# Optimization experiments

Hardware: AMD Instinct MI355X
Metric: run time of the kernel (lower is better)

## Reference

```python
import math
import jax
import jax.numpy as jnp
from jax import lax

D_MODEL = 1024
BATCH = 2
SEQ = 16384
DEPTH = 2

GRID_W = 64
CTX_LEN = 256
N_MOD = 9
D_FF = 2816
RMS_EPS = 1e-6
LN_EPS = 1e-5
F32 = jnp.float32
NEG_INF = -1e30

GLA_HEADS = 4
GLA_DK = 32
GLA_DV = 64
GLA_RANK = 16
GLA_GATE_TAU = 16.0
GLA_CHUNK = 64

NA_HEADS = 4
NA_DIM = 64
NA_ROWS = 8
NA_COLS = 16

DIFF_HEADS = 4
DIFF_DK = 32
DIFF_DV = 64
Q_BLOCK = 128
ROPE_BASE = 10000.0

CONV_CH = 256
CONV_K = 31

D_MIX = GLA_HEADS * GLA_DV + NA_HEADS * NA_DIM + DIFF_HEADS * DIFF_DV + CONV_CH
PROJ_SIZES = (GLA_HEADS * GLA_DK, GLA_HEADS * GLA_DK, GLA_HEADS * GLA_DV, GLA_HEADS * GLA_DV, GLA_RANK, GLA_RANK,
              NA_HEADS * NA_DIM, NA_HEADS * NA_DIM, NA_HEADS * NA_DIM,
              DIFF_HEADS * 2 * DIFF_DK, DIFF_HEADS * 2 * DIFF_DK, DIFF_HEADS * DIFF_DV,
              2 * CONV_CH)
D_PROJ = sum(PROJ_SIZES)


def rms_norm(x, w):
    xf = x.astype(F32)
    y = xf * lax.rsqrt(jnp.mean(xf * xf, axis=-1, keepdims=True) + RMS_EPS)
    return (y * w.astype(F32)).astype(x.dtype)


def layer_norm(x, g, b):
    xf = x.astype(F32)
    mu = jnp.mean(xf, axis=-1, keepdims=True)
    xc = xf - mu
    var = jnp.mean(xc * xc, axis=-1, keepdims=True)
    return (xc * lax.rsqrt(var + LN_EPS) * g.astype(F32) + b.astype(F32)).astype(x.dtype)


def modulate(x, shift, scale):
    return x * (1.0 + scale) + shift


def swiglu(h, w13, w2):
    a, u = jnp.split(h @ w13, 2, axis=-1)
    return (jax.nn.silu(a) * u) @ w2


def split_projection(z):
    offsets, acc = [], 0
    for s in PROJ_SIZES[:-1]:
        acc += s
        offsets.append(acc)
    return jnp.split(z, offsets, axis=-1)


def axial_rope_tables(seq, dim):
    t = jnp.arange(seq)
    row = (t // GRID_W).astype(F32)
    col = (t % GRID_W).astype(F32)
    half = dim // 2
    inv = 1.0 / (ROPE_BASE ** (jnp.arange(0, half, 2, dtype=F32) / half))
    ang_r = row[:, None] * inv
    ang_c = col[:, None] * inv
    ang = jnp.concatenate([ang_r, ang_r, ang_c, ang_c], axis=-1)
    return jnp.cos(ang), jnp.sin(ang)


def apply_rope(x, cos, sin):
    half = x.shape[-1] // 2

    def rot(u):
        u1, u2 = jnp.split(u, 2, axis=-1)
        return jnp.concatenate([-u2, u1], axis=-1)

    rotated = jnp.concatenate([rot(x[..., :half]), rot(x[..., half:])], axis=-1)
    cos = cos[None, :, None, :].astype(x.dtype)
    sin = sin[None, :, None, :].astype(x.dtype)
    return x * cos + rotated * sin


def softmax_attention(q, k, v):
    s = jnp.einsum('bqhd,bkhd->bhqk', q, k).astype(F32) * (q.shape[-1] ** -0.5)
    p = jax.nn.softmax(s, axis=-1).astype(v.dtype)
    return jnp.einsum('bhqk,bkhd->bqhd', p, v)


def gla_chunked(q, k, v, lg, s0):
    b_, l_, h_, dk = q.shape
    dv = v.shape[-1]
    n = l_ // GLA_CHUNK
    q, k, lg = [t.reshape(b_, n, GLA_CHUNK, h_, dk) for t in (q, k, lg)]
    v = v.reshape(b_, n, GLA_CHUNK, h_, dv)
    bcum = jnp.cumsum(lg, axis=2)
    blast = bcum[:, :, -1]
    q_in = q * jnp.exp(bcum)
    k_in = k * jnp.exp(-bcum)
    causal = jnp.tril(jnp.ones((GLA_CHUNK, GLA_CHUNK), dtype=bool))
    a = jnp.where(causal, jnp.einsum('bnihd,bnjhd->bnhij', q_in, k_in), 0.0)
    o_intra = jnp.einsum('bnhij,bnjhv->bnihv', a, v)
    k_out = k * jnp.exp(blast[:, :, None] - bcum)
    u = jnp.einsum('bnjhd,bnjhv->bnhdv', k_out, v)
    decay = jnp.exp(blast)

    def step(s, inp):
        dc, uc = inp
        return dc[..., None] * s + uc, s

    s_fin, s_prev = lax.scan(step, s0, (jnp.moveaxis(decay, 1, 0), jnp.moveaxis(u, 1, 0)))
    s_prev = jnp.moveaxis(s_prev, 0, 1)
    o_inter = jnp.einsum('bnihd,bnhdv->bnihv', q_in, s_prev)
    return (o_intra + o_inter).reshape(b_, l_, h_, dv), s_fin


def gla_final_state(k, v, lg):
    bcum = jnp.cumsum(lg, axis=1)
    kk = k * jnp.exp(bcum[:, -1:] - bcum)
    return jnp.einsum('blhd,blhv->bhdv', kk, v)


def gla_output(o, g, norm_w):
    b_, l_ = o.shape[:2]
    return rms_norm(o, norm_w).reshape(b_, l_, GLA_HEADS * GLA_DV) * jax.nn.silu(g)


def gla_group(px, pc, wa_f, ba_f, wa_b, ba_b, norm_w, ctx_out):
    def prep(p):
        q, k, v, g, a_f, a_b = p
        b_, l_ = q.shape[:2]
        q = q.reshape(b_, l_, GLA_HEADS, GLA_DK) * (GLA_DK ** -0.5)
        k = k.reshape(b_, l_, GLA_HEADS, GLA_DK)
        v = v.reshape(b_, l_, GLA_HEADS, GLA_DV)
        lg_f = (jax.nn.log_sigmoid(a_f @ wa_f + ba_f) / GLA_GATE_TAU).reshape(b_, l_, GLA_HEADS, GLA_DK)
        lg_b = (jax.nn.log_sigmoid(a_b @ wa_b + ba_b) / GLA_GATE_TAU).reshape(b_, l_, GLA_HEADS, GLA_DK)
        return q, k, v, g, lg_f, lg_b

    def flip(t):
        return jnp.flip(t, axis=1)

    qx, kx, vx, gx, fx, bx = prep(px)
    qc, kc, vc, gc, fc, bc = prep(pc)
    if ctx_out:
        zero = jnp.zeros((qc.shape[0], GLA_HEADS, GLA_DK, GLA_DV), qc.dtype)
        oc_f, sc_f = gla_chunked(qc, kc, vc, fc, zero)
        oc_b, sc_b = gla_chunked(flip(qc), flip(kc), flip(vc), flip(bc), zero)
        oc = gla_output(oc_f + flip(oc_b), gc, norm_w)
    else:
        sc_f = gla_final_state(kc, vc, fc)
        sc_b = gla_final_state(flip(kc), flip(vc), flip(bc))
        oc = None
    ox_f, _ = gla_chunked(qx, kx, vx, fx, sc_f)
    ox_b, _ = gla_chunked(flip(qx), flip(kx), flip(vx), flip(bx), sc_b)
    return gla_output(ox_f + flip(ox_b), gx, norm_w), oc


def neighborhood_attention(q, k, v, kc, vc, rpb, rows):
    b_, l_, h_, d = q.shape
    wr = min(NA_ROWS, rows)
    r = jnp.arange(rows)
    row_start = jnp.clip(r - wr // 2, 0, rows - wr)
    row_idx = row_start[:, None] + jnp.arange(wr)
    qg = q.reshape(b_, rows, GRID_W, h_, d) * (d ** -0.5)
    kg = k.reshape(b_, rows, GRID_W, h_, d)[:, row_idx]
    vg = v.reshape(b_, rows, GRID_W, h_, d)[:, row_idx]
    col = jnp.arange(GRID_W)
    col_start = jnp.clip(col - NA_COLS // 2, 0, GRID_W - NA_COLS)
    in_win = (col[None, :] >= col_start[:, None]) & (col[None, :] < col_start[:, None] + NA_COLS)
    row_off = row_idx - r[:, None] + (NA_ROWS - 1)
    col_off = jnp.clip(col[None, :] - col[:, None] + (NA_COLS - 1), 0, 2 * NA_COLS - 2)
    bias = rpb[:, row_off][..., col_off]
    bias = jnp.transpose(bias, (1, 0, 3, 2, 4)).astype(F32)
    s_win = jnp.einsum('brqhd,brikhd->brhqik', qg, kg).astype(F32) + bias
    s_win = jnp.where(in_win[:, None, :], s_win, NEG_INF)
    s_ctx = jnp.einsum('brqhd,bchd->brhqc', qg, kc).astype(F32)
    nwin = wr * GRID_W
    s = jnp.concatenate([s_win.reshape(b_, rows, h_, GRID_W, nwin), s_ctx], axis=-1)
    p = jax.nn.softmax(s, axis=-1).astype(v.dtype)
    p_win = p[..., :nwin].reshape(b_, rows, h_, GRID_W, wr, GRID_W)
    out = (jnp.einsum('brhqik,brikhd->brqhd', p_win, vg)
           + jnp.einsum('brhqc,bchd->brqhd', p[..., nwin:], vc))
    return out.reshape(b_, l_, h_ * d)


def na_group(px, pc, rpb, rows, ctx_out):
    def heads(p):
        b_, l_ = p[0].shape[:2]
        return [t.reshape(b_, l_, NA_HEADS, NA_DIM) for t in p]

    q, k, v = heads(px)
    qc, kc, vc = heads(pc)
    ox = neighborhood_attention(q, k, v, kc, vc, rpb, rows)
    if not ctx_out:
        return ox, None
    oc = softmax_attention(qc, kc, vc)
    return ox, oc.reshape(oc.shape[0], oc.shape[1], NA_HEADS * NA_DIM)


def diff_softmax_pair(q1, q2, k1, k2, v, lam):
    scale = DIFF_DK ** -0.5
    s1 = jnp.einsum('bqhd,bkhd->bhqk', q1, k1).astype(F32) * scale
    s2 = jnp.einsum('bqhd,bkhd->bhqk', q2, k2).astype(F32) * scale
    p = jax.nn.softmax(s1, axis=-1) - lam * jax.nn.softmax(s2, axis=-1)
    return jnp.einsum('bhqk,bkhd->bqhd', p.astype(v.dtype), v)


def diff_output(o, norm_w, lambda_init):
    b_, l_ = o.shape[:2]
    return (rms_norm(o, norm_w) * (1.0 - lambda_init)).reshape(b_, l_, DIFF_HEADS * DIFF_DV)


def diff_group(px, pc, lq1, lk1, lq2, lk2, norm_w, lambda_init, cos, sin, ctx_out):
    def heads(p):
        q, k, v = p
        b_, l_ = q.shape[:2]
        q = q.reshape(b_, l_, DIFF_HEADS, 2, DIFF_DK)
        k = k.reshape(b_, l_, DIFF_HEADS, 2, DIFF_DK)
        return q[..., 0, :], q[..., 1, :], k[..., 0, :], k[..., 1, :], v.reshape(b_, l_, DIFF_HEADS, DIFF_DV)

    q1, q2, k1, k2, v = heads(px)
    q1, q2, k1, k2 = [apply_rope(t, cos, sin) for t in (q1, q2, k1, k2)]
    q1c, q2c, k1c, k2c, vc = heads(pc)
    lam = (jnp.exp(jnp.sum(lq1.astype(F32) * lk1.astype(F32)))
           - jnp.exp(jnp.sum(lq2.astype(F32) * lk2.astype(F32))) + lambda_init)
    k1a = jnp.concatenate([k1c, k1], axis=1)
    k2a = jnp.concatenate([k2c, k2], axis=1)
    va = jnp.concatenate([vc, v], axis=1)
    b_, l_ = q1.shape[:2]
    nb = l_ // Q_BLOCK

    def blocks(t):
        return jnp.swapaxes(t.reshape(b_, nb, Q_BLOCK, DIFF_HEADS, DIFF_DK), 0, 1)

    o = lax.map(lambda qs: diff_softmax_pair(qs[0], qs[1], k1a, k2a, va, lam), (blocks(q1), blocks(q2)))
    o = jnp.swapaxes(o, 0, 1).reshape(b_, l_, DIFF_HEADS, DIFF_DV)
    ox = diff_output(o, norm_w, lambda_init)
    if not ctx_out:
        return ox, None
    return ox, diff_output(diff_softmax_pair(q1c, q2c, k1c, k2c, vc, lam), norm_w, lambda_init)


def conformer_conv(z, dw, dw_b, ln_g, ln_b, pw, pw_b):
    a, gte = jnp.split(z, 2, axis=-1)
    u = a * jax.nn.sigmoid(gte)
    u = lax.conv_general_dilated(u, dw[:, None, :], window_strides=(1,),
                                 padding=[(CONV_K // 2, CONV_K // 2)],
                                 dimension_numbers=('NWC', 'WIO', 'NWC'),
                                 feature_group_count=CONV_CH) + dw_b
# ... rest of the reference not shown
```

## Files before the change

kernel.hip:

```cpp
#include <hip/hip_runtime.h>
#include <hip/hip_cooperative_groups.h>
#include <cstdio>
#include <cstdint>
namespace cg = cooperative_groups;
#define MK_PER_PHASE 0
namespace pg8 {
#define PG8_LAS __attribute__((address_space(3)))
typedef unsigned short bf16_t;
typedef short bf16x8 __attribute__((ext_vector_type(8)));
typedef float f32x4 __attribute__((ext_vector_type(4)));
typedef unsigned u32x4 __attribute__((ext_vector_type(4)));
constexpr int BM = 256, BK = 64, HALF = 128, HTB = HALF * BK * 2  , STAGE_BYTES = 8 * HTB, NXCD = 8, WGM = 8;

__host__ __device__ __forceinline__ int lds_byte(int r, int c) { const int st = (r >> 4) * 2 + (c >> 5), rr = r & 15, cc = c & 31, ob = rr * 64 + cc * 2; return st * 1024 + (ob ^ (((ob >> 9) & 1) << 5)); }
__host__ __device__ __forceinline__ void stage_rc(int b, int& R, int& C) { const int st = b / 1024, sb = b % 1024, swz = sb ^ (((sb >> 9) & 1) << 5); R = (st >> 1) * 16 + swz / 64; C = (st & 1) * 32 + (swz % 64) / 2; }
__host__ __device__ __forceinline__ int perm32(int rho) { const int n = rho >> 4, i = rho & 15; return 8 * (i >> 2) + 4 * n + (i & 3); }

struct Unit { int pm, pn; };
struct Gemm { const bf16_t* A; const bf16_t* Bt; int M, N, K; };

struct StaticOrder {
    int nM, nN, nwg, G, c;
    __host__ __device__ void init(int M, int N, int G_, int c_) { nM = M / BM; nN = N / BM; nwg = nM * nN; G = G_; c = c_; }
    __host__ __device__ bool next(int i, Unit& u) const {
// ... 646 lines not shown
                    p[jj] = (dir == 0 ? (j0 <= i) : (j0 >= i)) ? a0[jj] : 0.f;
                    p[4 + jj] = (dir == 0 ? (j1 <= i) : (j1 >= i)) ? a1[jj] : 0.f;
                }
                u32x4 w; w.x = pk2(p[0], p[1]); w.y = pk2(p[2], p[3]); w.z = pk2(p[4], p[5]); w.w = pk2(p[6], p[7]);
                pf[qb] = __builtin_bit_cast(bf16x8, w);
            }
#pragma unroll
            for (int dvb = 0; dvb < 4; ++dvb) {
                const u16* vp = VT + (dvb * 16 + fr) * 64 + (2 * ip) * 16 + fq * 4;
                const s16x4 lo = *(const s16x4*)vp, hi = *(const s16x4*)(vp + 16);
                const bf16x8 vf = __builtin_shufflevector(lo, hi, 0, 1, 2, 3, 4, 5, 6, 7);
#pragma unroll
                for (int qb = 0; qb < 4; ++qb) O[qb][dvb] = __builtin_amdgcn_mfma_f32_16x16x32_bf16(vf, pf[qb], O[qb][dvb], 0, 0, 0);
            }
        }
    }
    const float* gnw = a.in[I_GNORM] + layer * 64;
    u16* MIX = (u16*)(a.ws + WS_A);
#pragma unroll
    for (int qb = 0; qb < 4; ++qb) {
        float ss = 0.f;
#pragma unroll
        for (int dvb = 0; dvb < 4; ++dvb)
#pragma unroll
            for (int jj = 0; jj < 4; ++jj) ss += O[qb][dvb][jj] * O[qb][dvb][jj];
        ss += __shfl_xor(ss, 16); ss += __shfl_xor(ss, 32);
        const float r = rsqrtf(ss * (1.0f / 64.0f) + 1e-6f);
        const int row = row_of(b, c, qb * 16 + fr);
#pragma unroll
        for (int dvb = 0; dvb < 4; ++dvb) {
            const int v0 = dvb * 16 + fq * 4;
            const s16x4 g4 = *(const s16x4*)(P + (size_t)row * DPROJ + C_GG + h * 64 + v0);
            const f32x4 nw = *(const f32x4*)(gnw + v0);
            float o[4];
#pragma unroll
            for (int jj = 0; jj < 4; ++jj) o[jj] = O[qb][dvb][jj] * r * nw[jj] * silu_f(bf2f((u16)g4[jj]));
            u32x2 w; w.x = pk2(o[0], o[1]); w.y = pk2(o[2], o[3]);
            *(u32x2*)(MIX + (size_t)row * D + h * 64 + v0) = w;
        }
    }
    WAVE_SYNC();
}

__device__ __forceinline__ void conv_unit(const Args& a, int layer, int unit, uchar* lds, const bf16x8 (&wf)[2][8]) {
    int tid = threadIdx.x; asm volatile("" : "+v"(tid)); const int lane = tid & 63, wave = tid >> 6, fr = lane & 15, fq = lane >> 4;
    int t0, L, rowbase;
    if (unit < 1024) { const int b = unit >> 9; t0 = (unit & 511) * 32; L = SEQ; rowbase = b * SEQ; }
    else { const int uu = unit - 1024, b = uu >> 3; t0 = (uu & 7) * 32; L = CTXL; rowbase = MX + b * CTXL; }
    const u16* P = (const u16*)(a.ws + WS_X);
    float* Ub = (float*)lds;
    float* Y = (float*)(lds + 65536);
    u16* Z = (u16*)(lds + 98304);
    for (int i = tid; i < 62 * 64; i += 512) {
        const int p = i >> 6, c4 = (i & 63) * 4, t = t0 - 15 + p;
        f32x4 u = (f32x4){0.f, 0.f, 0.f, 0.f};
        if (t >= 0 && t < L) {
            const u16* pr = P + (size_t)(rowbase + t) * DPROJ;
            const s16x4 av = *(const s16x4*)(pr + C_CA + c4), gv = *(const s16x4*)(pr + C_CG + c4);
#pragma unroll
            for (int e = 0; e < 4; ++e) { const float g = bf2f((u16)gv[e]); u[e] = bf2f((u16)av[e]) / (1.0f + __expf(-g)); }
        }
        *(f32x4*)(Ub + p * 256 + c4) = u;
    }
    __syncthreads();
    {
        const int c = tid & 255, th = tid >> 8;
        const float* dw = a.in[I_CDW] + (size_t)layer * 31 * 256 + c;
        float w[31];
#pragma unroll
        for (int k = 0; k < 31; ++k) w[k] = dw[k * 256];
        const float bias = a.in[I_CDWB][layer * 256 + c];
        float uw[46];
#pragma unroll
        for (int i = 0; i < 46; ++i) uw[i] = Ub[(th * 16 + i) * 256 + c];
#pragma unroll
        for (int tt = 0; tt < 16; ++tt) {
            float acc = bias;
#pragma unroll
            for (int k = 0; k < 31; ++k) acc += w[k] * uw[tt + k];
            Y[(th * 16 + tt) * 256 + c] = acc;
        }
    }
    __syncthreads();
    {
        const f32x4 g4 = *(const f32x4*)(a.in[I_CLNG] + layer * 256 + lane * 4), b4 = *(const f32x4*)(a.in[I_CLNB] + layer * 256 + lane * 4);
#pragma unroll
        for (int q = 0; q < 4; ++q) {
            const int t = wave * 4 + q;
            const f32x4 v = *(const f32x4*)(Y + t * 256 + lane * 4);
            const float mu = wave_sum((v.x + v.y) + (v.z + v.w)) * (1.0f / 256.0f);
            const f32x4 dlt = v - mu;
            const float var = wave_sum((dlt.x * dlt.x + dlt.y * dlt.y) + (dlt.z * dlt.z + dlt.w * dlt.w)) * (1.0f / 256.0f);
            const float rs = rsqrtf(var + 1e-5f);
            float z[4];
#pragma unroll
            for (int e = 0; e < 4; ++e) z[e] = silu_f(dlt[e] * rs * g4[e] + b4[e]);
            u32x2 w; w.x = pk2(z[0], z[1]); w.y = pk2(z[2], z[3]);
            *(u32x2*)(Z + t * 264 + lane * 4) = w;
        }
    }
    __syncthreads();
    {
        f32x4 acc[2][2];
#pragma unroll
        for (int i = 0; i < 2; ++i)
#pragma unroll
            for (int j = 0; j < 2; ++j) acc[i][j] = (f32x4){0.f, 0.f, 0.f, 0.f};
#pragma unroll
        for (int ks = 0; ks < 8; ++ks) {
            bf16x8 zf[2];
#pragma unroll
            for (int tb = 0; tb < 2; ++tb) zf[tb] = *(const bf16x8*)(Z + (tb * 16 + fr) * 264 + ks * 32 + fq * 8);
#pragma unroll
            for (int nbi = 0; nbi < 2; ++nbi)
#pragma unroll
                for (int tb = 0; tb < 2; ++tb) acc[nbi][tb] = __builtin_amdgcn_mfma_f32_16x16x32_bf16(wf[nbi][ks], zf[tb], acc[nbi][tb], 0, 0, 0);
        }
        u16* MIX = (u16*)(a.ws + WS_A);
#pragma unroll
        for (int nbi = 0; nbi < 2; ++nbi) {
            const int n0 = (wave * 2 + nbi) * 16 + fq * 4;
            const f32x4 pb = *(const f32x4*)(a.in[I_CPWB] + layer * 256 + n0);
#pragma unroll
            for (int tb = 0; tb < 2; ++tb) {
                const int row = rowbase + t0 + tb * 16 + fr;
                u32x2 w; w.x = pk2(acc[nbi][tb][0] + pb[0], acc[nbi][tb][1] + pb[1]); w.y = pk2(acc[nbi][tb][2] + pb[2], acc[nbi][tb][3] + pb[3]);
                *(u32x2*)(MIX + (size_t)row * D + 768 + n0) = w;
            }
        }
    }
    __syncthreads();
}

typedef float f32x2_t __attribute__((ext_vector_type(2)));
typedef __bf16 bf16x2_t __attribute__((ext_vector_type(2)));
__device__ __forceinline__ unsigned cvtpk_s(float lo, float hi) { f32x2_t v = {lo, hi}; bf16x2_t b = __builtin_convertvector(v, bf16x2_t); return __builtin_bit_cast(unsigned, b); }
__device__ __forceinline__ bf16x8 pack8(const f32x4& p0, const f32x4& p1) {
    u32x4 w; w.x = cvtpk_s(p0[0], p0[1]); w.y = cvtpk_s(p0[2], p0[3]); w.z = cvtpk_s(p1[0], p1[1]); w.w = cvtpk_s(p1[2], p1[3]);
    return __builtin_bit_cast(bf16x8, w);
}
__device__ __forceinline__ bf16x8 load_scaled8(const u16* p, float sc, float& n2) {
    const bf16x8 raw = *(const bf16x8*)p; bf16x8 o;
#pragma unroll
    for (int i = 0; i < 8; ++i) { const u16 r = f2bf(bf2f((u16)raw[i]) * sc); const float f = bf2f(r); n2 += f * f; o[i] = (short)r; }
    return o;
}

__device__ __forceinline__ void diff_unit(const Args& a, int layer, int b, int h, int q0row, int ntiles, uchar* lds) {
    int tid = threadIdx.x; asm volatile("" : "+v"(tid)); const int lane = tid & 63, wave = tid >> 6, fr = lane & 15, fq = lane >> 4;
    const u16* P = (const u16*)(a.ws + WS_X);
    const u16* VTD = (const u16*)(a.ws + WS_VTD) + (size_t)(b * 4 + h) * 64 * NKEY;
    const unsigned* ctl = (const unsigned*)(a.ws + WS_CTL) + layer * 64;
    u16* Ks = (u16*)lds;
    u16* Vs = (u16*)(lds + 2 * 64 * 72 * 2);
    const float C2 = 0.17677669529663687f * LOG2E;
    bf16x8 qf[2][2]; float negb[2][2];
#pragma unroll
    for (int qb = 0; qb < 2; ++qb)
#pragma unroll
        for (int s = 0; s < 2; ++s) {
            const int row = q0row + wave * 32 + qb * 16 + fr; float n2 = 0.f;
            qf[qb][s] = load_scaled8(P + (size_t)row * DPROJ + C_DQ + h * 64 + s * 32 + fq * 8, C2, n2);
            n2 += __shfl_xor(n2, 16); n2 += __shfl_xor(n2, 32);
            const float km = __uint_as_float(ctl[(b * 4 + h) * 2 + s]);
            negb[qb][s] = -sqrtf(n2 * km);
        }
    f32x4 O[2][2][4], Ls[2][2];
    const bf16x8 ones = (bf16x8){(short)0x3F80, (short)0x3F80, (short)0x3F80, (short)0x3F80, (short)0x3F80, (short)0x3F80, (short)0x3F80, (short)0x3F80};
#pragma unroll
    for (int qb = 0; qb < 2; ++qb)
#pragma unroll
        for (int s = 0; s < 2; ++s) { Ls[qb][s] = (f32x4){0.f, 0.f, 0.f, 0.f};
#pragma unroll
            for (int dvb = 0; dvb < 4; ++dvb) O[qb][s][dvb] = (f32x4){0.f, 0.f, 0.f, 0.f}; }
    const int sr = tid >> 3, pc = tid & 7;
    auto kaddr = [&](int t) -> const u16* { const int krow = (t < 4) ? (MX + b * CTXL + t * 64 + sr) : (b * SEQ + (t - 4) * 64 + sr); return P + (size_t)krow * DPROJ + C_DK + h * 64 + pc * 8; };
    auto vaddr = [&](int t) -> const u16* { return VTD + (size_t)sr * NKEY + t * 64 + pc * 8; };
    auto compute_tile = [&](const u16* Kb, const u16* Vb) {
        f32x4 S0[2][2], S1[2][2];
        bf16x8 pfr[2][2];
        bf16x8 vfr[4];
#define DIFF_QK(g) do { const int i_ = (g) >> 1, s_ = (g) & 1; \
            const bf16x8 kf0 = *(const bf16x8*)(Kb + ((2 * i_) * 16 + fr) * 72 + s_ * 32 + fq * 8), kf1 = *(const bf16x8*)(Kb + ((2 * i_ + 1) * 16 + fr) * 72 + s_ * 32 + fq * 8); \
            _Pragma("unroll") for (int qb = 0; qb < 2; ++qb) { const float nb = negb[qb][s_]; const f32x4 c0 = (f32x4){nb, nb, nb, nb}; \
                S0[(g) & 1][qb] = __builtin_amdgcn_mfma_f32_16x16x32_bf16(kf0, qf[qb][s_], c0, 0, 0, 0); \
                S1[(g) & 1][qb] = __builtin_amdgcn_mfma_f32_16x16x32_bf16(kf1, qf[qb][s_], c0, 0, 0, 0); } } while (0)
#define DIFF_EXP(g) do { _Pragma("unroll") for (int qb = 0; qb < 2; ++qb) { f32x4 e0, e1; \
                _Pragma("unroll") for (int j = 0; j < 4; ++j) { e0[j] = __builtin_amdgcn_exp2f(S0[(g) & 1][qb][j]); e1[j] = __builtin_amdgcn_exp2f(S1[(g) & 1][qb][j]); } \
                pfr[(g) & 1][qb] = pack8(e0, e1); } } while (0)
#define DIFF_VLOAD(i_) do { _Pragma("unroll") for (int dvb = 0; dvb < 4; ++dvb) { const u16* vp = Vb + (dvb * 16 + fr) * 72 + (2 * (i_)) * 16 + fq * 4; \
                const s16x4 lo = *(const s16x4*)vp, hi = *(const s16x4*)(vp + 16); vfr[dvb] = __builtin_shufflevector(lo, hi, 0, 1, 2, 3, 4, 5, 6, 7); } } while (0)
#define DIFF_PV(g) do { const int s_ = (g) & 1; \
            _Pragma("unroll") for (int qb = 0; qb < 2; ++qb) Ls[qb][s_] = __builtin_amdgcn_mfma_f32_16x16x32_bf16(ones, pfr[(g) & 1][qb], Ls[qb][s_], 0, 0, 0); \
            _Pragma("unroll") for (int dvb = 0; dvb < 4; ++dvb) _Pragma("unroll") for (int qb = 0; qb < 2; ++qb) \
                O[qb][s_][dvb] = __builtin_amdgcn_mfma_f32_16x16x32_bf16(vfr[dvb], pfr[(g) & 1][qb], O[qb][s_][dvb], 0, 0, 0); } while (0)
        DIFF_QK(0); DIFF_VLOAD(0);
        DIFF_QK(1); DIFF_EXP(0);
        DIFF_QK(2); DIFF_EXP(1); DIFF_PV(0);
        DIFF_QK(3); DIFF_EXP(2); DIFF_PV(1); DIFF_VLOAD(1);
        DIFF_EXP(3); DIFF_PV(2);
        DIFF_PV(3);
#undef DIFF_QK
#undef DIFF_EXP
#undef DIFF_VLOAD
#undef DIFF_PV
    };
    bf16x8 kA = *(const bf16x8*)kaddr(0), vA = *(const bf16x8*)vaddr(0), kB = *(const bf16x8*)kaddr(1), vB = *(const bf16x8*)vaddr(1);
    __syncthreads();
#pragma unroll 1
    for (int t = 0; t < ntiles; t += 2) {
        *(bf16x8*)(Ks + sr * 72 + pc * 8) = kA; *(bf16x8*)(Vs + sr * 72 + pc * 8) = vA;
        __syncthreads();
        if (t + 2 < ntiles) { kA = *(const bf16x8*)kaddr(t + 2); vA = *(const bf16x8*)vaddr(t + 2); }
        compute_tile(Ks, Vs);
        *(bf16x8*)(Ks + 64 * 72 + sr * 72 + pc * 8) = kB; *(bf16x8*)(Vs + 64 * 72 + sr * 72 + pc * 8) = vB;
        __syncthreads();
        if (t + 3 < ntiles) { kB = *(const bf16x8*)kaddr(t + 3); vB = *(const bf16x8*)vaddr(t + 3); }
        compute_tile(Ks + 64 * 72, Vs + 64 * 72);
    }
    const float lam_init = (layer == 0) ? 0.2f : (0.8f - 0.6f * 0.7408182206817179f);
    float d1 = 0.f, d2 = 0.f;
    if (lane < 32) { d1 = a.in[I_LQ1][layer * 32 + lane] * a.in[I_LK1][layer * 32 + lane]; d2 = a.in[I_LQ2][layer * 32 + lane] * a.in[I_LK2][layer * 32 + lane]; }
    const float lam = expf(wave_sum(d1)) - expf(wave_sum(d2)) + lam_init;
    const float* dnw = a.in[I_DNORM] + layer * 64;
    u16* MIX = (u16*)(a.ws + WS_A);
#pragma unroll
    for (int qb = 0; qb < 2; ++qb) {
        const float l1 = Ls[qb][0][0], l2 = Ls[qb][1][0];
        const float i1 = 1.0f / l1, i2 = lam / l2;
        f32x4 o[4]; float ss = 0.f;
#pragma unroll
        for (int dvb = 0; dvb < 4; ++dvb) { o[dvb] = O[qb][0][dvb] * i1 - O[qb][1][dvb] * i2; ss += (o[dvb][0] * o[dvb][0] + o[dvb][1] * o[dvb][1]) + (o[dvb][2] * o[dvb][2] + o[dvb][3] * o[dvb][3]); }
        ss += __shfl_xor(ss, 16); ss += __shfl_xor(ss, 32);
        const float r = rsqrtf(ss * (1.0f / 64.0f) + 1e-6f) * (1.0f - lam_init);
        const int row = q0row + wave * 32 + qb * 16 + fr;
#pragma unroll
        for (int dvb = 0; dvb < 4; ++dvb) {
            const int v0 = dvb * 16 + fq * 4; const f32x4 nw = *(const f32x4*)(dnw + v0);
            u32x2 w; w.x = pk2(o[dvb][0] * r * nw[0], o[dvb][1] * r * nw[1]); w.y = pk2(o[dvb][2] * r * nw[2], o[dvb][3] * r * nw[3]);
            *(u32x2*)(MIX + (size_t)row * D + 512 + h * 64 + v0) = w;
        }
    }
}

__device__ __forceinline__ void na_wave(const Args& a, int layer, bool ctxq, int wu, int lane) {
    asm volatile("" : "+v"(lane));
    const int fr = lane & 15, fq = lane >> 4;
    const u16* P = (const u16*)(a.ws + WS_X);
    int b, h, r, qblk, qrow;
    if (!ctxq) { qblk = wu & 3; h = (wu >> 2) & 3; r = (wu >> 4) & 255; b = wu >> 12; qrow = b * SEQ + r * 64 + qblk * 16 + fr; }
    else { qblk = wu & 15; h = (wu >> 4) & 3; b = wu >> 6; r = 0; qrow = MX + b * CTXL + qblk * 16 + fr; }
    const int c = qblk * 16 + fr;
    const u16* VTN = (const u16*)(a.ws + WS_VTN) + (size_t)(b * 4 + h) * 64 * NKEY;
    const float C2 = 0.125f * LOG2E;
    bf16x8 qf[2]; float n2 = 0.f;
#pragma unroll
    for (int ks = 0; ks < 2; ++ks) qf[ks] = load_scaled8(P + (size_t)qrow * DPROJ + C_NQ + h * 64 + ks * 32 + fq * 8, C2, n2);
    n2 += __shfl_xor(n2, 16); n2 += __shfl_xor(n2, 32);
    const float km = __uint_as_float(((const unsigned*)(a.ws + WS_CTL))[layer * 64 + 16 + b * 4 + h]);
    const float bmax = ((const float*)(a.ws + WS_MISC))[8192 + layer];
    const float negb = -(sqrtf(n2 * km) + bmax * LOG2E);
    const float* rpb = a.in[I_RPB] + (size_t)(layer * 4 + h) * 15 * 31;
    const int rs = min(max(r - 4, 0), 248), cs = min(max(c - 8, 0), 48);
    f32x4 O[4]; float ls = 0.f;
#pragma unroll
    for (int dvb = 0; dvb < 4; ++dvb) O[dvb] = (f32x4){0.f, 0.f, 0.f, 0.f};
    const int nwh = (qblk == 0 || qblk == 3) ? 1 : 2, nwin = ctxq ? 0 : 8 * nwh, nsteps = nwin + 8;
    struct NaStep { bf16x8 kf[2][2]; s16x4 vlo[4], vhi[4]; float iv[2][4]; };
    auto load_step = [&](int st, NaStep& S) {
        int t, i; bool win;
        if (st < nwin) { win = true; if (nwh == 2) { t = st >> 1; i = st & 1; } else { t = st; i = (qblk == 3) ? 1 : 0; } }
        else { win = false; const int s2 = st - nwin; t = s2 >> 1; i = s2 & 1; }
        const int kr = rs + t;
        const int krow0 = win ? (b * SEQ + kr * 64) : (MX + b * CTXL + t * 64);
        const int key0 = win ? (CTXL + kr * 64) : (t * 64);
#pragma unroll
        for (int kbb = 0; kbb < 2; ++kbb) {
            const int kb = 2 * i + kbb;
#pragma unroll
            for (int ks = 0; ks < 2; ++ks) S.kf[kbb][ks] = *(const bf16x8*)(P + (size_t)(krow0 + kb * 16 + fr) * DPROJ + C_NK + h * 64 + ks * 32 + fq * 8);
#pragma unroll
            for (int j = 0; j < 4; ++j) {
                float iv = negb;
                if (win) { const int kc = kb * 16 + fq * 4 + j; const bool inw = (kc >= cs) && (kc < cs + 16);
                    const int co = min(max(kc - c + 15, 0), 30);
                    const float bias = rpb[(kr - r + 7) * 31 + co];
                    iv = inw ? (bias * LOG2E + negb) : -1e30f; }
                S.iv[kbb][j] = iv;
            }
        }
#pragma unroll
        for (int dvb = 0; dvb < 4; ++dvb) {
            const u16* vp = VTN + (size_t)(dvb * 16 + fr) * NKEY + key0 + (2 * i) * 16 + fq * 4;
            S.vlo[dvb] = *(const s16x4*)vp; S.vhi[dvb] = *(const s16x4*)(vp + 16);
        }
    };
    auto compute_step = [&](const NaStep& S) {
        f32x4 acc[2];
#pragma unroll
        for (int kbb = 0; kbb < 2; ++kbb) {
            acc[kbb] = (f32x4){S.iv[kbb][0], S.iv[kbb][1], S.iv[kbb][2], S.iv[kbb][3]};
#pragma unroll
            for (int ks = 0; ks < 2; ++ks) acc[kbb] = __builtin_amdgcn_mfma_f32_16x16x32_bf16(S.kf[kbb][ks], qf[ks], acc[kbb], 0, 0, 0);
#pragma unroll
            for (int j = 0; j < 4; ++j) acc[kbb][j] = __builtin_amdgcn_exp2f(acc[kbb][j]);
            ls += (acc[kbb][0] + acc[kbb][1]) + (acc[kbb][2] + acc[kbb][3]);
        }
        const bf16x8 pf = pack8(acc[0], acc[1]);
#pragma unroll
        for (int dvb = 0; dvb < 4; ++dvb) {
            const bf16x8 vf = __builtin_shufflevector(S.vlo[dvb], S.vhi[dvb], 0, 1, 2, 3, 4, 5, 6, 7);
            O[dvb] = __builtin_amdgcn_mfma_f32_16x16x32_bf16(vf, pf, O[dvb], 0, 0, 0);
        }
    };
    {
        NaStep SA, SB;
        load_step(0, SA);
#pragma unroll 1
        for (int st = 0; st < nsteps; st += 2) {
            load_step(st + 1, SB);
            compute_step(SA);
            if (st + 2 < nsteps) load_step(st + 2, SA);
            compute_step(SB);
        }
    }
    ls += __shfl_xor(ls, 16); ls += __shfl_xor(ls, 32);
    const float il = 1.0f / ls;
    u16* MIX = (u16*)(a.ws + WS_A);
#pragma unroll
    for (int dvb = 0; dvb < 4; ++dvb) {
        u32x2 w; w.x = pk2(O[dvb][0] * il, O[dvb][1] * il); w.y = pk2(O[dvb][2] * il, O[dvb][3] * il);
        *(u32x2*)(MIX + (size_t)qrow * D + 256 + h * 64 + dvb * 16 + fq * 4) = w;
    }
}


#ifndef PROBE_DIFF
#define PROBE_DIFF 1
#endif
#ifndef PROBE_NA
#define PROBE_NA 1
#endif
#ifndef PROBE_G13
#define PROBE_G13 1
#endif
#ifndef PROBE_G1
#define PROBE_G1 1
#endif
#ifndef PROBE_CONV
#define PROBE_CONV 1
#endif
#ifndef PROBE_G3
#define PROBE_G3 1
#endif
#ifndef PROBE_NORM
#define PROBE_NORM 1
#endif
template <int PHMASK, int PH> __device__ __forceinline__ void phase_body(unsigned char* lds) {
#if defined(__HIP_DEVICE_COMPILE__)
    const __attribute__((address_space(4))) Args* kp = (const __attribute__((address_space(4))) Args*)__builtin_amdgcn_kernarg_segment_ptr();
    asm volatile("" : "+s"(kp));
    Args a; __builtin_memcpy(&a, (const void*)kp, sizeof(Args));
#else
    Args a{};
#endif
    int tid = threadIdx.x; asm volatile("" : "+v"(tid)); const int lane = tid & 63, wave = __builtin_amdgcn_readfirstlane(tid >> 6), G = gridDim.x, bid = blockIdx.x;
    u16* const Abuf = (u16*)(a.ws + WS_A);
    u16* const Xbuf = (u16*)(a.ws + WS_X);
    if constexpr (PH == 0) { if constexpr ((PHMASK & 1) != 0) phase_prep(a, lds); }
    else if constexpr (PH == NPHASE - 1) { if constexpr ((PHMASK & 2) != 0) phase_final(a); }
    else {
        constexpr int layer = (PH - 1) / 12, sp = (PH - 1) % 12;
        constexpr bool last = (layer == 1);
        constexpr int Mpost = last ? MX : MT;
        if constexpr (sp == 0) { if constexpr ((PHMASK & 2) != 0) for (int rep = 0; rep < PROBE_NORM; ++rep) phase_norm(a, layer, 0, MT, layer == 0); }
        if constexpr (sp == 3) { if constexpr ((PHMASK & 2) != 0) for (int rep = 0; rep < PROBE_NORM; ++rep) phase_norm(a, layer, 1, MT, false); }
        if constexpr (sp == 9) { if constexpr ((PHMASK & 2) != 0) for (int rep = 0; rep < PROBE_NORM; ++rep) phase_norm(a, layer, 2, Mpost, false); }
        if constexpr ((sp == 1 || sp == 10) && (PHMASK & 4)) {
            const int M = (sp == 1) ? MT : Mpost;
            pg8::Gemm g{Abuf, (const u16*)(a.ws + WS_W13) + (size_t)(layer * 2 + (sp == 1 ? 0 : 1)) * 2 * DFF * D, M, 2 * DFF, D};
            pg8::StaticOrder S; S.init(M, 2 * DFF, G, bid);
            EpiSwiglu E{Xbuf};
            for (int rep = 0; rep < PROBE_G13; ++rep) pg8::gemm_phase<EpiSwiglu, pg8::StaticOrder, true, true>((LAS unsigned char*)lds, g, S, E);
        }
        if constexpr ((sp == 2 || sp == 11) && (PHMASK & 4)) {
            const int M = (sp == 2) ? MT : Mpost;
            pg8::Gemm g{Xbuf, (const u16*)(a.ws + WS_W2) + (size_t)(layer * 2 + (sp == 2 ? 0 : 1)) * D * DFF, M, D, DFF};
            pg8::StaticOrder S; S.init(M, D, G, bid);
            EpiResid E{a.out, (float*)(a.ws + WS_HC), modp(a, layer, 0, sp == 2 ? 2 : 8), 0.5f};
            pg8::gemm_phase<EpiResid, pg8::StaticOrder, true, true>((LAS unsigned char*)lds, g, S, E);
        }
        if constexpr (sp == 4 && (PHMASK & 4)) {
            pg8::Gemm g{Abuf, (const u16*)(a.ws + WS_WIN) + (size_t)layer * NPROJ * D, MT, NPROJ, D};
            pg8::StaticOrder S; S.init(MT, NPROJ, G, bid);
            EpiProj E{Xbuf};
            pg8::gemm_phase<EpiProj, pg8::StaticOrder, true, true>((LAS unsigned char*)lds, g, S, E);
        }
        if constexpr (sp == 5) {
            if constexpr ((PHMASK & 8) != 0) for (int u = bid; u < 2 * NCH; u += G) prep_unit(a, layer, u, lds);
            __syncthreads();
            if constexpr ((PHMASK & 16) != 0) for (int rep = 0; rep < PROBE_G1; ++rep) {
                const int gw = bid * 8 + wave, NGW = G * 8;
                for (int wu = gw; wu < 4096; wu += NGW) {
                    const int dir = wu & 1, h = (wu >> 1) & 3, xc = (wu >> 3) & 255, b = wu >> 11;
                    gla_g1_wave(a, layer, b, xc + 4, h, dir, lds + wave * 16384, lane);
                }
                for (int j = 0; j < 64; ++j) if ((j * 32) % NGW == gw) {
                    const int dir = j & 1, h = (j >> 1) & 3, c = (j >> 3) & 3, b = j >> 5;
                    gla_g1_wave(a, layer, b, c, h, dir, lds + wave * 16384, lane);
                }
            }
            __syncthreads();
            const int ncu = last ? 1024 : 1040;
            if constexpr ((PHMASK & 32) != 0) {
                bf16x8 wf[2][8];
                { const u16* PWT = (const u16*)(a.ws + WS_PWT) + (size_t)layer * 256 * 256; const int fr = lane & 15, fq = lane >> 4;
#pragma unroll
                  for (int nbi = 0; nbi < 2; ++nbi)
#pragma unroll
                    for (int ks = 0; ks < 8; ++ks) wf[nbi][ks] = *(const bf16x8*)(PWT + (size_t)((wave * 2 + nbi) * 16 + fr) * 256 + ks * 32 + fq * 8); }
                for (int rep = 0; rep < PROBE_CONV; ++rep) for (int u = bid; u < ncu; u += G) conv_unit(a, layer, u, lds, wf);
            }
        }
        if constexpr (sp == 6) {
            if constexpr ((PHMASK & 64) != 0) gla_scan(a, lds);
            if constexpr ((PHMASK & 128) != 0) for (int rep = 0; rep < PROBE_NA; ++rep) for (int wu = bid * 8 + wave; wu < 2 * 256 * 16; wu += G * 8) na_wave(a, layer, false, wu, lane);
            if constexpr ((PHMASK & 128) != 0 && !last) for (int wu = bid * 8 + wave; wu < 2 * 4 * 16; wu += G * 8) na_wave(a, layer, true, wu, lane);
            if constexpr ((PHMASK & 256) != 0) for (int rep = 0; rep < PROBE_DIFF; ++rep) for (int u = bid; u < 512; u += G) { const int b = u >> 8, h = (u >> 6) & 3, qb = u & 63; diff_unit(a, layer, b, h, b * SEQ + qb * 256, NCH, lds); }
            if constexpr ((PHMASK & 256) != 0 && !last) for (int u = bid; u < 8; u += G) { const int b = u >> 2, h = u & 3; diff_unit(a, layer, b, h, MX + b * CTXL, 4, lds); }
        }
        if constexpr (sp == 7) {
            __syncthreads();
            if constexpr ((PHMASK & 512) != 0) for (int rep = 0; rep < PROBE_G3; ++rep) for (int wu = bid * 8 + wave; wu < 2 * NCH * 4; wu += G * 8) { const int c = (wu >> 2) % NCH; if (last && c < 4) continue; gla_g3_wave(a, layer, wu, lds + wave * 16384, lane); }
        }
        if constexpr (sp == 8 && (PHMASK & 4)) {
            pg8::Gemm g{Abuf, (const u16*)(a.ws + WS_WOUT) + (size_t)layer * D * D, Mpost, D, D};
            pg8::StaticOrder S; S.init(Mpost, D, G, bid);
            EpiResid E{a.out, (float*)(a.ws + WS_HC), modp(a, layer, 0, 5), 1.0f};
            pg8::gemm_phase<EpiResid, pg8::StaticOrder, true, true>((LAS unsigned char*)lds, g, S, E);
        }
    }
}
template <int PHMASK, int PH> __device__ __forceinline__ void run_phase(int lo, int hi, unsigned char* lds, cg::grid_group& grid) {
    if (lo <= PH && PH < hi) { if (PH > lo) grid.sync(); phase_body<PHMASK, PH>(lds); }
}
template <int PHMASK> __device__ __forceinline__ void run_phases(const Args& a, unsigned char* lds) {
    cg::grid_group grid = cg::this_grid();
    const int lo = a.ph_lo, hi = a.ph_hi;
#define RP(k) run_phase<PHMASK, k>(lo, hi, lds, grid);
    RP(0) RP(1) RP(2) RP(3) RP(4) RP(5) RP(6) RP(7) RP(8) RP(9) RP(10) RP(11) RP(12) RP(13) RP(14) RP(15) RP(16) RP(17) RP(18) RP(19) RP(20) RP(21) RP(22) RP(23) RP(24) RP(25)
#undef RP
}
extern __shared__ __attribute__((aligned(16))) unsigned char dyn_lds[];
template <int PM> __global__ void __launch_bounds__(512, 2) part_fwd(Args a) { run_phases<PM>(a, dyn_lds); }
#ifndef MK_PER_PHASE
#define MK_PER_PHASE 0
#endif
#if !MK_PER_PHASE
__global__ void __launch_bounds__(512, 2) mega_fwd(Args a) { run_phases<0xFFFF>(a, dyn_lds); }
#define MAIN_KERNEL mega_fwd
#else
#define MAIN_KERNEL part_fwd<4>
#endif
#ifndef MK_PER_PHASE
#define MK_PER_PHASE 0
#endif
extern "C" void kernel_launch(void* const* d_in, const int* in_sizes, int n_in, void* d_out, int out_size, void* d_ws, size_t ws_size, hipStream_t stream) {
    static int grid = 0;
    if (grid == 0) {
        if (n_in != 33 || ws_size < WS_END) { fprintf(stderr, "kernel_launch: unexpected n_in %d / ws_size %zu (need %zu)\n", n_in, ws_size, (size_t)WS_END); grid = -1; return; }
        int dev = 0, cus = 0, per_cu = 0;
        hipGetDevice(&dev); hipDeviceGetAttribute(&cus, hipDeviceAttributeMultiprocessorCount, dev);
        if (hipFuncSetAttribute((const void*)MAIN_KERNEL, hipFuncAttributeMaxDynamicSharedMemorySize, LDS_BYTES) != hipSuccess) { fprintf(stderr, "kernel_launch: hipFuncSetAttribute failed\n"); grid = -1; return; }
#if MK_PER_PHASE
        (void)hipFuncSetAttribute((const void*)part_fwd<1>, hipFuncAttributeMaxDynamicSharedMemorySize, LDS_BYTES); (void)hipFuncSetAttribute((const void*)part_fwd<2>, hipFuncAttributeMaxDynamicSharedMemorySize, LDS_BYTES);
        (void)hipFuncSetAttribute((const void*)part_fwd<4>, hipFuncAttributeMaxDynamicSharedMemorySize, LDS_BYTES); (void)hipFuncSetAttribute((const void*)part_fwd<56>, hipFuncAttributeMaxDynamicSharedMemorySize, LDS_BYTES);
        (void)hipFuncSetAttribute((const void*)part_fwd<448>, hipFuncAttributeMaxDynamicSharedMemorySize, LDS_BYTES); (void)hipFuncSetAttribute((const void*)part_fwd<512>, hipFuncAttributeMaxDynamicSharedMemorySize, LDS_BYTES);
#endif
        if (hipOccupancyMaxActiveBlocksPerMultiprocessor(&per_cu, (const void*)MAIN_KERNEL, 512, LDS_BYTES) != hipSuccess || per_cu < 1) { fprintf(stderr, "kernel_launch: occupancy query says %d\n", per_cu); per_cu = 1; }
        (void)hipGetLastError();
        grid = cus;
    }
    if (grid < 0) return;
    hipMemsetAsync((char*)d_ws + WS_CTL, 0, 4096, stream);
    Args a{};
    for (int i = 0; i < 33; ++i) a.in[i] = (const float*)d_in[i];
    a.out = (float*)d_out; a.ws = (unsigned char*)d_ws;
#if MK_PER_PHASE
    for (int ph = 0; ph < NPHASE; ++ph) {
        a.ph_lo = ph; a.ph_hi = ph + 1;
        const int sp = (ph == 0 || ph == NPHASE - 1) ? -1 : (ph - 1) % 12;
        if (ph == 0) hipLaunchKernelGGL(part_fwd<1>, dim3(grid), dim3(512), LDS_BYTES, stream, a);
        else if (sp == -1 || sp == 0 || sp == 3 || sp == 9) hipLaunchKernelGGL(part_fwd<2>, dim3(grid), dim3(512), LDS_BYTES, stream, a);
        else if (sp == 5) hipLaunchKernelGGL(part_fwd<56>, dim3(grid), dim3(512), LDS_BYTES, stream, a);
        else if (sp == 6) hipLaunchKernelGGL(part_fwd<448>, dim3(grid), dim3(512), LDS_BYTES, stream, a);
        else if (sp == 7) hipLaunchKernelGGL(part_fwd<512>, dim3(grid), dim3(512), LDS_BYTES, stream, a);
        else hipLaunchKernelGGL(part_fwd<4>, dim3(grid), dim3(512), LDS_BYTES, stream, a);
    }
#else
    a.ph_lo = 0; a.ph_hi = NPHASE;
    void* args[] = {&a};
    hipError_t e = hipLaunchCooperativeKernel((const void*)mega_fwd, dim3(grid), dim3(512), args, LDS_BYTES, stream);
    if (e != hipSuccess) fprintf(stderr, "kernel_launch: cooperative launch failed: %s (grid %d)\n", hipGetErrorString(e), grid);
#endif
}
```

Before: 6.739 ms.

## Replace per-wave neighbourhood attention with block-level MFMA tiles and swizzled K LDS

Replaces the per-wave neighbourhood-attention path for latent tokens with a workgroup-level unit. Each unit stages K and V tiles for the row window plus the context prefix in LDS and computes scores and PV with bf16 MFMA, masking out-of-window columns and adding the relative position bias. The K tile layout in LDS, shared with the differential-attention path, changes from padded rows of 72 to an XOR-swizzled layout of stride 64, meant to avoid bank conflicts and save LDS. The Args struct is now passed by reference instead of being copied from kernarg memory in each phase. The trade-off is more MFMA work on masked tiles plus extra block-level synchronisation.

Result: faster. 6.446 ms (-4.3%).

```diff
diff --git a/kernel.hip b/kernel.hip
--- a/kernel.hip
+++ b/kernel.hip
@@ -822,7 +822,7 @@
     const u16* VTD = (const u16*)(a.ws + WS_VTD) + (size_t)(b * 4 + h) * 64 * NKEY;
     const unsigned* ctl = (const unsigned*)(a.ws + WS_CTL) + layer * 64;
     u16* Ks = (u16*)lds;
-    u16* Vs = (u16*)(lds + 2 * 64 * 72 * 2);
+    u16* Vs = (u16*)(lds + 2 * 64 * 64 * 2);
     const float C2 = 0.17677669529663687f * LOG2E;
     bf16x8 qf[2][2]; float negb[2][2];
 #pragma unroll
@@ -851,7 +851,7 @@
         bf16x8 pfr[2][2];
         bf16x8 vfr[4];
 #define DIFF_QK(g) do { const int i_ = (g) >> 1, s_ = (g) & 1; \
-            const bf16x8 kf0 = *(const bf16x8*)(Kb + ((2 * i_) * 16 + fr) * 72 + s_ * 32 + fq * 8), kf1 = *(const bf16x8*)(Kb + ((2 * i_ + 1) * 16 + fr) * 72 + s_ * 32 + fq * 8); \
+            const bf16x8 kf0 = *(const bf16x8*)(Kb + ((2 * i_) * 16 + fr) * 64 + (((s_ * 4 + fq) ^ (fr >> 1)) * 8)), kf1 = *(const bf16x8*)(Kb + ((2 * i_ + 1) * 16 + fr) * 64 + (((s_ * 4 + fq) ^ (fr >> 1)) * 8)); \
             _Pragma("unroll") for (int qb = 0; qb < 2; ++qb) { const float nb = negb[qb][s_]; const f32x4 c0 = (f32x4){nb, nb, nb, nb}; \
                 S0[(g) & 1][qb] = __builtin_amdgcn_mfma_f32_16x16x32_bf16(kf0, qf[qb][s_], c0, 0, 0, 0); \
                 S1[(g) & 1][qb] = __builtin_amdgcn_mfma_f32_16x16x32_bf16(kf1, qf[qb][s_], c0, 0, 0, 0); } } while (0)
@@ -879,14 +879,14 @@
     __syncthreads();
 #pragma unroll 1
     for (int t = 0; t < ntiles; t += 2) {
-        *(bf16x8*)(Ks + sr * 72 + pc * 8) = kA; *(bf16x8*)(Vs + sr * 72 + pc * 8) = vA;
+        *(bf16x8*)(Ks + sr * 64 + ((pc ^ ((sr >> 1) & 7)) * 8)) = kA; *(bf16x8*)(Vs + sr * 72 + pc * 8) = vA;
         __syncthreads();
         if (t + 2 < ntiles) { kA = *(const bf16x8*)kaddr(t + 2); vA = *(const bf16x8*)vaddr(t + 2); }
         compute_tile(Ks, Vs);
-        *(bf16x8*)(Ks + 64 * 72 + sr * 72 + pc * 8) = kB; *(bf16x8*)(Vs + 64 * 72 + sr * 72 + pc * 8) = vB;
+        *(bf16x8*)(Ks + 64 * 64 + sr * 64 + ((pc ^ ((sr >> 1) & 7)) * 8)) = kB; *(bf16x8*)(Vs + 64 * 72 + sr * 72 + pc * 8) = vB;
         __syncthreads();
         if (t + 3 < ntiles) { kB = *(const bf16x8*)kaddr(t + 3); vB = *(const bf16x8*)vaddr(t + 3); }
-        compute_tile(Ks + 64 * 72, Vs + 64 * 72);
+        compute_tile(Ks + 64 * 64, Vs + 64 * 72);
     }
     const float lam_init = (layer == 0) ? 0.2f : (0.8f - 0.6f * 0.7408182206817179f);
     float d1 = 0.f, d2 = 0.f;
@@ -1001,6 +1001,115 @@
     for (int dvb = 0; dvb < 4; ++dvb) {
         u32x2 w; w.x = pk2(O[dvb][0] * il, O[dvb][1] * il); w.y = pk2(O[dvb][2] * il, O[dvb][3] * il);
         *(u32x2*)(MIX + (size_t)qrow * D + 256 + h * 64 + dvb * 16 + fq * 4) = w;
+    }
+}
+
+
+template <int QH> __device__ __forceinline__ void na_unit(const Args& a, int layer, int b, int h, int g, uchar* lds) {
+    int tid = threadIdx.x; asm volatile("" : "+v"(tid)); const int lane = tid & 63, wave = __builtin_amdgcn_readfirstlane(tid >> 6), fr = lane & 15, fq = lane >> 4;
+    const u16* P = (const u16*)(a.ws + WS_X);
+    const u16* VTN = (const u16*)(a.ws + WS_VTN) + (size_t)(b * 4 + h) * 64 * NKEY;
+    u16* Ks = (u16*)lds;
+    u16* Vs = (u16*)(lds + 2 * 64 * 64 * 2);
+    const int r = 8 * g + wave, rsw = min(max(r - 4, 0), 248);
+    const float C2 = 0.125f * LOG2E;
+    const float km = __uint_as_float(((const unsigned*)(a.ws + WS_CTL))[layer * 64 + 16 + b * 4 + h]);
+    const float bmax = ((const float*)(a.ws + WS_MISC))[8192 + layer];
+    const float* rpb = a.in[I_RPB] + (size_t)(layer * 4 + h) * 15 * 31;
+    bf16x8 qf[2][2]; float negb[2], ls[2];
+    unsigned mlo = 0u;
+#pragma unroll
+    for (int qq = 0; qq < 2; ++qq) {
+        const int qblk = 2 * QH + qq;
+        const int qrow = b * SEQ + r * 64 + qblk * 16 + fr; float n2 = 0.f;
+#pragma unroll
+        for (int ks = 0; ks < 2; ++ks) qf[qq][ks] = load_scaled8(P + (size_t)qrow * DPROJ + C_NQ + h * 64 + ks * 32 + fq * 8, C2, n2);
+        n2 += __shfl_xor(n2, 16); n2 += __shfl_xor(n2, 32);
+        negb[qq] = -(sqrtf(n2 * km) + bmax * LOG2E); ls[qq] = 0.f;
+        const int c = qblk * 16 + fr, cs = min(max(c - 8, 0), 48);
+#pragma unroll
+        for (int kb = 0; kb < 4; ++kb)
+#pragma unroll
+            for (int j = 0; j < 4; ++j) { const int kc = kb * 16 + fq * 4 + j; const unsigned bit = (kc >= cs && kc < cs + 16) ? 1u : 0u; const int idx = (qq * 4 + kb) * 4 + j;
+                mlo |= bit << idx; }
+    }
+    f32x4 O[2][4];
+#pragma unroll
+    for (int qq = 0; qq < 2; ++qq)
+#pragma unroll
+        for (int dvb = 0; dvb < 4; ++dvb) O[qq][dvb] = (f32x4){0.f, 0.f, 0.f, 0.f};
+    const int lo = min(max(8 * g - 4, 0), 248), hi = min(max(8 * g + 3, 0), 248) + 7, nwin = hi - lo + 1, ntiles = nwin + 4;
+    const int sr = tid >> 3, pc = tid & 7;
+    auto kaddr = [&](int t) -> const u16* { const int krow = (t < nwin) ? (b * SEQ + (lo + t) * 64 + sr) : (MX + b * CTXL + (t - nwin) * 64 + sr); return P + (size_t)krow * DPROJ + C_NK + h * 64 + pc * 8; };
+    auto vaddr = [&](int t) -> const u16* { const int key0 = (t < nwin) ? (CTXL + (lo + t) * 64) : ((t - nwin) * 64); return VTN + (size_t)sr * NKEY + key0 + pc * 8; };
+    bf16x8 kreg = *(const bf16x8*)kaddr(0), vreg = *(const bf16x8*)vaddr(0);
+    __syncthreads();
+#pragma unroll 1
+    for (int t = 0; t < ntiles; ++t) {
+        u16* Kb = Ks + (t & 1) * 64 * 64; u16* Vb = Vs + (t & 1) * 64 * 72;
+        *(bf16x8*)(Kb + sr * 64 + ((pc ^ ((sr >> 1) & 7)) * 8)) = kreg; *(bf16x8*)(Vb + sr * 72 + pc * 8) = vreg;
+        __syncthreads();
+        if (t + 1 < ntiles) { kreg = *(const bf16x8*)kaddr(t + 1); vreg = *(const bf16x8*)vaddr(t + 1); }
+        const bool win = t < nwin; const int kr = lo + t;
+        if (win && (kr < rsw || kr > rsw + 7)) continue;
+        float bl[3][4];
+        if (win) {
+#pragma unroll
+            for (int dl = 0; dl < 3; ++dl)
+#pragma unroll
+                for (int j = 0; j < 4; ++j) { const int co = min(max(16 * (dl - 1) + fq * 4 + j - fr + 15, 0), 30); bl[dl][j] = rpb[(kr - r + 7) * 31 + co] * LOG2E; }
+        }
+#pragma unroll
+        for (int i = 0; i < 2; ++i) {
+            bf16x8 kf[2][2], vf[4];
+#pragma unroll
+            for (int kbb = 0; kbb < 2; ++kbb)
+#pragma unroll
+                for (int ks = 0; ks < 2; ++ks) kf[kbb][ks] = *(const bf16x8*)(Kb + ((2 * i + kbb) * 16 + fr) * 64 + (((ks * 4 + fq) ^ (fr >> 1)) * 8));
+#pragma unroll
+            for (int dvb = 0; dvb < 4; ++dvb) { const u16* vp = Vb + (dvb * 16 + fr) * 72 + (2 * i) * 16 + fq * 4;
+                const s16x4 vlo = *(const s16x4*)vp, vhi = *(const s16x4*)(vp + 16); vf[dvb] = __builtin_shufflevector(vlo, vhi, 0, 1, 2, 3, 4, 5, 6, 7); }
+#pragma unroll
+            for (int qq = 0; qq < 2; ++qq) {
+                const int qblk = 2 * QH + qq;
+                if (win && ((qblk == 0 && i == 1) || (qblk == 3 && i == 0))) continue;
+                f32x4 p[2];
+#pragma unroll
+                for (int kbb = 0; kbb < 2; ++kbb) {
+                    const int kb = 2 * i + kbb, dl = kb - qblk;
+                    if (win && (dl < -1 || dl > 1)) { p[kbb] = (f32x4){0.f, 0.f, 0.f, 0.f}; continue; }
+                    f32x4 acc;
+#pragma unroll
+                    for (int j = 0; j < 4; ++j) {
+                        float iv = negb[qq];
+                        if (win) { const int idx = (qq * 4 + kb) * 4 + j; const bool inw = (mlo >> idx) & 1u;
+                            iv = inw ? (bl[(dl + 1) < 0 ? 0 : ((dl + 1) > 2 ? 2 : (dl + 1))][j] + negb[qq]) : -1e30f; }
+                        acc[j] = iv;
+                    }
+#pragma unroll
+                    for (int ks = 0; ks < 2; ++ks) acc = __builtin_amdgcn_mfma_f32_16x16x32_bf16(kf[kbb][ks], qf[qq][ks], acc, 0, 0, 0);
+#pragma unroll
+                    for (int j = 0; j < 4; ++j) acc[j] = __builtin_amdgcn_exp2f(acc[j]);
+                    ls[qq] += (acc[0] + acc[1]) + (acc[2] + acc[3]);
+                    p[kbb] = acc;
+                }
+                const bf16x8 pf = pack8(p[0], p[1]);
+#pragma unroll
+                for (int dvb = 0; dvb < 4; ++dvb) O[qq][dvb] = __builtin_amdgcn_mfma_f32_16x16x32_bf16(vf[dvb], pf, O[qq][dvb], 0, 0, 0);
+            }
+        }
+    }
+    u16* MIX = (u16*)(a.ws + WS_A);
+#pragma unroll
+    for (int qq = 0; qq < 2; ++qq) {
+        const int qblk = 2 * QH + qq;
+        float l = ls[qq]; l += __shfl_xor(l, 16); l += __shfl_xor(l, 32);
+        const float il = 1.0f / l; const int qrow = b * SEQ + r * 64 + qblk * 16 + fr;
+#pragma unroll
+        for (int dvb = 0; dvb < 4; ++dvb) {
+            u32x2 w; w.x = pk2(O[qq][dvb][0] * il, O[qq][dvb][1] * il); w.y = pk2(O[qq][dvb][2] * il, O[qq][dvb][3] * il);
+            *(u32x2*)(MIX + (size_t)qrow * D + 256 + h * 64 + dvb * 16 + fq * 4) = w;
+        }
     }
 }
 
@@ -1026,14 +1135,7 @@
 #ifndef PROBE_NORM
 #define PROBE_NORM 1
 #endif
-template <int PHMASK, int PH> __device__ __forceinline__ void phase_body(unsigned char* lds) {
-#if defined(__HIP_DEVICE_COMPILE__)
-    const __attribute__((address_space(4))) Args* kp = (const __attribute__((address_space(4))) Args*)__builtin_amdgcn_kernarg_segment_ptr();
-    asm volatile("" : "+s"(kp));
-    Args a; __builtin_memcpy(&a, (const void*)kp, sizeof(Args));
-#else
-    Args a{};
-#endif
+template <int PHMASK, int PH> __device__ __forceinline__ void phase_body(const Args& a, unsigned char* lds) {
     int tid = threadIdx.x; asm volatile("" : "+v"(tid)); const int lane = tid & 63, wave = __builtin_amdgcn_readfirstlane(tid >> 6), G = gridDim.x, bid = blockIdx.x;
     u16* const Abuf = (u16*)(a.ws + WS_A);
     u16* const Xbuf = (u16*)(a.ws + WS_X);
@@ -1094,7 +1196,7 @@
         }
         if constexpr (sp == 6) {
             if constexpr ((PHMASK & 64) != 0) gla_scan(a, lds);
-            if constexpr ((PHMASK & 128) != 0) for (int rep = 0; rep < PROBE_NA; ++rep) for (int wu = bid * 8 + wave; wu < 2 * 256 * 16; wu += G * 8) na_wave(a, layer, false, wu, lane);
+            if constexpr ((PHMASK & 128) != 0) for (int rep = 0; rep < PROBE_NA; ++rep) for (int u = bid; u < 512; u += G) { const int uu = u >> 1; if (u & 1) na_unit<1>(a, layer, uu >> 7, (uu >> 5) & 3, uu & 31, lds); else na_unit<0>(a, layer, uu >> 7, (uu >> 5) & 3, uu & 31, lds); }
             if constexpr ((PHMASK & 128) != 0 && !last) for (int wu = bid * 8 + wave; wu < 2 * 4 * 16; wu += G * 8) na_wave(a, layer, true, wu, lane);
             if constexpr ((PHMASK & 256) != 0) for (int rep = 0; rep < PROBE_DIFF; ++rep) for (int u = bid; u < 512; u += G) { const int b = u >> 8, h = (u >> 6) & 3, qb = u & 63; diff_unit(a, layer, b, h, b * SEQ + qb * 256, NCH, lds); }
             if constexpr ((PHMASK & 256) != 0 && !last) for (int u = bid; u < 8; u += G) { const int b = u >> 2, h = u & 3; diff_unit(a, layer, b, h, MX + b * CTXL, 4, lds); }
@@ -1111,13 +1213,13 @@
         }
     }
 }
-template <int PHMASK, int PH> __device__ __forceinline__ void run_phase(int lo, int hi, unsigned char* lds, cg::grid_group& grid) {
-    if (lo <= PH && PH < hi) { if (PH > lo) grid.sync(); phase_body<PHMASK, PH>(lds); }
+template <int PHMASK, int PH> __device__ __forceinline__ void run_phase(const Args& a, int lo, int hi, unsigned char* lds, cg::grid_group& grid) {
+    if (lo <= PH && PH < hi) { if (PH > lo) grid.sync(); phase_body<PHMASK, PH>(a, lds); }
 }
 template <int PHMASK> __device__ __forceinline__ void run_phases(const Args& a, unsigned char* lds) {
     cg::grid_group grid = cg::this_grid();
     const int lo = a.ph_lo, hi = a.ph_hi;
-#define RP(k) run_phase<PHMASK, k>(lo, hi, lds, grid);
+#define RP(k) run_phase<PHMASK, k>(a, lo, hi, lds, grid);
     RP(0) RP(1) RP(2) RP(3) RP(4) RP(5) RP(6) RP(7) RP(8) RP(9) RP(10) RP(11) RP(12) RP(13) RP(14) RP(15) RP(16) RP(17) RP(18) RP(19) RP(20) RP(21) RP(22) RP(23) RP(24) RP(25)
 #undef RP
 }
```
